# Performance work log

Measured on AMD Instinct MI355X. Metric: run time of the kernel, lower is better.

Reference implementation:

```python
import jax, jax.numpy as jnp
from jax import lax

D_MODEL = 1024
BATCH = 2
SEQ = 16384
DEPTH = 2
DEC_BATCH = 32
DEC_SEQ = 64
PAST_LEN = 1024

CHUNK = 64
N_MEM = 256
EPS = 1e-6
MLA_HEADS = 8
Q_RANK = 256
KV_RANK = 128
NOPE_DIM = 64
ROPE_DIM = 32
QK_DIM = NOPE_DIM + ROPE_DIM
V_DIM = 64
ROPE_THETA = 10000.0
MLA_SCALE = QK_DIM ** -0.5
Q_BLOCK = 128
ML_HEADS = 4
ML_DH = 128
ML_WIDTH = ML_HEADS * ML_DH
CONV_W = 4
XA_HEADS = 4
XA_DH = D_MODEL // XA_HEADS
XA_SCALE = XA_DH ** -0.5
D_FF = 4 * D_MODEL
OFF_QA = 0
OFF_KVA = OFF_QA + Q_RANK
OFF_KR = OFF_KVA + KV_RANK
OFF_MQK = OFF_KR + ROPE_DIM
OFF_MV = OFF_MQK + 2 * ML_WIDTH
OFF_MI = OFF_MV + ML_WIDTH
OFF_MF = OFF_MI + ML_HEADS
OFF_MO = OFF_MF + ML_HEADS
IN_COLS = OFF_MO + ML_WIDTH


f32 = jnp.float32


def rmsnorm(x, g):
    x32 = x.astype(f32)
    y = x32 * lax.rsqrt(jnp.mean(x32 * x32, axis=-1, keepdims=True) + EPS)
    return (y * g.astype(f32)).astype(x.dtype)


def apply_rope(x, pos):
    half = ROPE_DIM // 2
    inv_freq = ROPE_THETA ** (-jnp.arange(half, dtype=f32) / half)
    ang = pos.astype(f32)[:, None] * inv_freq[None, :]
    ang = ang.reshape(ang.shape[:1] + (1,) * (x.ndim - 3) + (half,))
    cos, sin = jnp.cos(ang), jnp.sin(ang)
    x32 = x.astype(f32)
    x1, x2 = x32[..., :half], x32[..., half:]
    return jnp.concatenate([x1 * cos - x2 * sin, x1 * sin + x2 * cos], axis=-1).astype(x.dtype)


def causal_conv(x, buf, w, b):
    S = x.shape[1]
    xp = jnp.concatenate([buf.astype(x.dtype), x], axis=1)
    y = b + sum(xp[:, j:j + S] * w[j] for j in range(CONV_W))
    return jax.nn.silu(y), xp[:, S:]


def softmax_attend(q, k, v, mask, scale):
    s = jnp.einsum('bqhd,bkhd->bhqk', q.astype(f32), k.astype(f32)) * scale
    if mask is not None:
        s = jnp.where(mask, s, -jnp.inf)
    p = jax.nn.softmax(s, axis=-1)
    return jnp.einsum('bhqk,bkhd->bqhd', p, v.astype(f32)).astype(v.dtype)


def split_projections(p, pos, conv_buf, P):
    B, S, _ = p.shape
    q_lat = rmsnorm(p[..., OFF_QA:OFF_KVA], P['g_qa'])
    q = (q_lat @ P['w_q_up']).reshape(B, S, MLA_HEADS, QK_DIM)
    q = jnp.concatenate([q[..., :NOPE_DIM], apply_rope(q[..., NOPE_DIM:], pos)], axis=-1)
    q = rmsnorm(q, P['g_qnorm'])
    c_kv = rmsnorm(p[..., OFF_KVA:OFF_KR], P['g_kva'])
    k_rope = apply_rope(p[..., OFF_KR:OFF_MQK], pos)
    qk, new_buf = causal_conv(p[..., OFF_MQK:OFF_MV], conv_buf, P['w_conv'], P['b_conv'])
    mq = qk[..., :ML_WIDTH].reshape(B, S, ML_HEADS, ML_DH)
    mk = qk[..., ML_WIDTH:].reshape(B, S, ML_HEADS, ML_DH) * (ML_DH ** -0.5)
    mv = p[..., OFF_MV:OFF_MI].reshape(B, S, ML_HEADS, ML_DH)
    ig = (p[..., OFF_MI:OFF_MF] + P['b_igate']).astype(f32)
    logf = jax.nn.log_sigmoid((p[..., OFF_MF:OFF_MO] + P['b_fgate']).astype(f32))
    og = jax.nn.sigmoid(p[..., OFF_MO:IN_COLS])
    return q, c_kv, k_rope, mq, mk, mv, ig, logf, og, new_buf


def mla_kv(c_kv, k_rope, P):
    B, T, _ = c_kv.shape
    kv = (c_kv @ P['w_kv_up']).reshape(B, T, MLA_HEADS, NOPE_DIM + V_DIM)
    k_r = jnp.broadcast_to(k_rope[:, :, None, :], (B, T, MLA_HEADS, ROPE_DIM))
    k = rmsnorm(jnp.concatenate([kv[..., :NOPE_DIM], k_r], axis=-1), P['g_knorm'])
    return k, kv[..., NOPE_DIM:]


def mla_prompt(q, k, v):
    B, S = q.shape[:2]
    nb = S // Q_BLOCK
    qb = jnp.moveaxis(q.reshape(B, nb, Q_BLOCK, MLA_HEADS, QK_DIM), 1, 0)
    k_chunk = jnp.arange(S) // CHUNK

    def block(args):
        qi, bi = args
        q_chunk = (bi * Q_BLOCK + jnp.arange(Q_BLOCK)) // CHUNK
        mask = k_chunk[None, :] <= q_chunk[:, None]
        return softmax_attend(qi, k, v, mask, MLA_SCALE)

    o = lax.map(block, (qb, jnp.arange(nb)))
    return jnp.moveaxis(o, 0, 1).reshape(B, S, MLA_HEADS * V_DIM)


def mlstm_chunk(state, q, k, v, ig, logf):
    C, n, m = state
    q, k, v = (jnp.swapaxes(a, 1, 2) for a in (q, k, v))
    ig, logf = jnp.swapaxes(ig, 1, 2), jnp.swapaxes(logf, 1, 2)
    L = q.shape[2]
    b = jnp.cumsum(logf, axis=-1)
    causal = jnp.tril(jnp.ones((L, L), dtype=bool))
    d = jnp.where(causal, b[..., :, None] - b[..., None, :] + ig[..., None, :], -jnp.inf)
    inter = b + m[..., None]
    m_t = jnp.maximum(inter, jnp.max(d, axis=-1))
    w = jnp.exp(d - m_t[..., None])
    a_inter = jnp.exp(inter - m_t)
    sqk = jnp.einsum('bhtd,bhsd->bhts', q, k) * w
    num = a_inter[..., None] * jnp.einsum('bhtd,bhde->bhte', q, C) + jnp.einsum('bhts,bhse->bhte', sqk, v)
    qn = a_inter * jnp.einsum('bhtd,bhd->bht', q, n) + jnp.sum(sqk, axis=-1)
    h = num / jnp.maximum(jnp.abs(qn), jnp.exp(-m_t))[..., None]
    b_last = b[..., -1]
    m_end = m_t[..., -1]
    decay = jnp.exp(b_last + m - m_end)
    wk = jnp.exp(b_last[..., None] - b + ig - m_end[..., None])
    C_new = decay[..., None, None] * C + jnp.einsum('bhs,bhsd,bhse->bhde', wk, k, v)
    n_new = decay[..., None] * n + jnp.einsum('bhs,bhsd->bhd', wk, k)
    return jnp.swapaxes(h, 1, 2), (C_new, n_new, m_end)


def mlstm_prompt(mq, mk, mv, ig, logf):
    B, S = mq.shape[:2]
    nc = S // CHUNK

    def to_chunks(a):
        return jnp.moveaxis(a.astype(f32).reshape((B, nc, CHUNK) + a.shape[2:]), 1, 0)

    init = (jnp.zeros((B, ML_HEADS, ML_DH, ML_DH), f32),
            jnp.zeros((B, ML_HEADS, ML_DH), f32),
            jnp.zeros((B, ML_HEADS), f32))

    def step(carry, xs):
        h, carry = mlstm_chunk(carry, *xs)
        return carry, h

    st, h = lax.scan(step, init, tuple(to_chunks(a) for a in (mq, mk, mv, ig, logf)))
    return jnp.moveaxis(h, 0, 1).reshape(B, S, ML_HEADS, ML_DH), st


def mem_kv(mem, P):
    B = mem.shape[0]
    hm = rmsnorm(mem, P['g_mem'])
    k = rmsnorm((hm @ P['w_xk']).reshape(B, N_MEM, XA_HEADS, XA_DH), P['g_xk'])
    v = (hm @ P['w_xv']).reshape(B, N_MEM, XA_HEADS, XA_DH)
    return k, v


def run_layer(x, pos, conv_buf, mlstm_state, past_ckv, past_krope, mem_k, mem_v, P, prompt):
    B, S, _ = x.shape
    p = rmsnorm(x, P['g_mix']) @ P['w_in']
    q, c_kv, k_rope, mq, mk, mv, ig, logf, og, new_buf = split_projections(p, pos, conv_buf, P)
    if prompt:
        k, v = mla_kv(c_kv, k_rope, P)
        a = mla_prompt(q, k, v)
        hm, st = mlstm_prompt(mq, mk, mv, ig, logf)
    else:
        k, v = mla_kv(jnp.concatenate([past_ckv.astype(c_kv.dtype), c_kv], axis=1),
                      jnp.concatenate([past_krope.astype(k_rope.dtype), k_rope], axis=1), P)
        a = softmax_attend(q, k, v, None, MLA_SCALE).reshape(B, S, MLA_HEADS * V_DIM)
        hm, st = mlstm_chunk(tuple(s.astype(f32) for s in mlstm_state),
                             mq.astype(f32), mk.astype(f32), mv.astype(f32), ig, logf)
    hm = rmsnorm(hm.astype(x.dtype), P['g_mhead']).reshape(B, S, ML_WIDTH) * og
    x = x + jnp.concatenate([a, hm], axis=-1) @ P['w_out']
    hx = rmsnorm(x, P['g_xattn'])
    qx = rmsnorm((hx @ P['w_xq']).reshape(B, S, XA_HEADS, XA_DH), P['g_xq'])
    ox = softmax_attend(qx, mem_k, mem_v, None, XA_SCALE).reshape(B, S, D_MODEL)
    x = x + ox @ P['w_xo']
    hf = rmsnorm(x, P['g_mlp'])
    x = x + jnp.square(jax.nn.relu(hf @ P['w_ff1'])) @ P['w_ff2']
    C, n, m = st
    return x, (c_kv, k_rope, C, n, m, new_buf)


def setup_inputs(seed: int = 0) -> dict:
    key = jax.random.key(seed)
    ks = iter(jax.random.split(key, 64))
    L = DEPTH

    def nrm(shape, scale=1.0):
        return jax.random.normal(next(ks), shape, f32) * scale

    def gain(shape):
        return 1.0 + nrm(shape, 0.01)

    return {
        'x_prompt': nrm((BATCH, SEQ, D_MODEL)),
        'x_sample': nrm((DEC_BATCH, DEC_SEQ, D_MODEL)),
        'cache_mla_ckv': nrm((L, DEC_BATCH, PAST_LEN, KV_RANK)),
        'cache_mla_krope': nrm((L, DEC_BATCH, PAST_LEN, ROPE_DIM)),
        'state_mlstm_C': nrm((L, DEC_BATCH, ML_HEADS, ML_DH, ML_DH), 0.05),
        'state_mlstm_n': nrm((L, DEC_BATCH, ML_HEADS, ML_DH), 0.5),
        'state_mlstm_m': nrm((L, DEC_BATCH, ML_HEADS), 0.5),
        'state_mlstm_conv': nrm((L, DEC_BATCH, CONV_W - 1, 2 * ML_WIDTH)),
        'cache_mem_k': nrm((L, DEC_BATCH, N_MEM, XA_HEADS, XA_DH)),
        'cache_mem_v': nrm((L, DEC_BATCH, N_MEM, XA_HEADS, XA_DH)),
        'mem_prompt': nrm((BATCH, N_MEM, D_MODEL)),
        'g_mix': gain((L, D_MODEL)),
        'w_in': nrm((L, D_MODEL, IN_COLS), D_MODEL ** -0.5),
        'g_qa': gain((L, Q_RANK)),
        'w_q_up': nrm((L, Q_RANK, MLA_HEADS * QK_DIM), Q_RANK ** -0.5),
        'g_qnorm': gain((L, QK_DIM)),
        'g_kva': gain((L, KV_RANK)),
        'w_kv_up': nrm((L, KV_RANK, MLA_HEADS * (NOPE_DIM + V_DIM)), KV_RANK ** -0.5),
        'g_knorm': gain((L, QK_DIM)),
        'w_conv': nrm((L, CONV_W, 2 * ML_WIDTH), 0.5),
        'b_conv': nrm((L, 2 * ML_WIDTH), 0.02),
        'b_igate': nrm((L, ML_HEADS), 0.1),
        'b_fgate': jnp.linspace(3.0, 6.0, ML_HEADS, dtype=f32)[None, :] + nrm((L, ML_HEADS), 0.01),
        'g_mhead': gain((L, ML_HEADS, ML_DH)),
        'w_out': nrm((L, D_MODEL, D_MODEL), D_MODEL ** -0.5),
        'g_xattn': gain((L, D_MODEL)),
        'g_mem': gain((L, D_MODEL)),
        'w_xq': nrm((L, D_MODEL, D_MODEL), D_MODEL ** -0.5),
        'w_xk': nrm((L, D_MODEL, D_MODEL), D_MODEL ** -0.5),
        'w_xv': nrm((L, D_MODEL, D_MODEL), D_MODEL ** -0.5),
        'g_xq': gain((L, XA_DH)),
        'g_xk': gain((L, XA_DH)),
        'w_xo': nrm((L, D_MODEL, D_MODEL), D_MODEL ** -0.5),
        'g_mlp': gain((L, D_MODEL)),
        'w_ff1': nrm((L, D_MODEL, D_FF), D_MODEL ** -0.5),
        'w_ff2': nrm((L, D_FF, D_MODEL), D_FF ** -0.5),
    }


def reference(x_prompt, x_sample, cache_mla_ckv, cache_mla_krope, state_mlstm_C, state_mlstm_n,
              state_mlstm_m, state_mlstm_conv, cache_mem_k, cache_mem_v, mem_prompt,
              g_mix, w_in, g_qa, w_q_up, g_qnorm, g_kva, w_kv_up, g_knorm, w_conv, b_conv,
              b_igate, b_fgate, g_mhead, w_out, g_xattn, g_mem, w_xq, w_xk, w_xv, g_xq, g_xk,
# ... rest of the reference not shown
```

## Files before the change

kernel.hip:

```cpp
#include <hip/hip_runtime.h>
#include <hip/hip_cooperative_groups.h>
#include <stdint.h>
#include <stdio.h>
namespace cg = cooperative_groups;

typedef unsigned short u16;
typedef short bf16x8 __attribute__((ext_vector_type(8)));
typedef short s16x4 __attribute__((ext_vector_type(4)));
typedef float f32x16 __attribute__((ext_vector_type(16)));
typedef __bf16 bfv2 __attribute__((ext_vector_type(2)));
typedef float fv2 __attribute__((ext_vector_type(2)));
typedef unsigned u32x4 __attribute__((ext_vector_type(4)));
#define DI __device__ __forceinline__
#define MFMA(a, b, c) __builtin_amdgcn_mfma_f32_32x32x16_bf16((a), (b), (c), 0, 0, 0)

constexpr int NP = 32768;
constexpr int NS = 2048;
constexpr int NTOK = NP + NS;
constexpr int NROWS = NP + 32 * 1088;
constexpr int INC = 2472;
constexpr float EPS = 1e-6f;
constexpr float LOG2E = 1.4426950408889634f;
constexpr int NITEM = 2048 + 128;
constexpr int LDA = 1088;
// ... 631 lines not shown
    for (int et = 0; et < NE; et++)
#pragma unroll
      for (int g = 0; g < 4; g++) {
        uint2 v;
        v.x = pk2(o[et][4 * g + 0] * inv, o[et][4 * g + 1] * inv);
        v.y = pk2(o[et][4 * g + 2] * inv, o[et][4 * g + 3] * inv);
        *(uint2*)(Orow + et * 32 + 8 * g + 4 * h) = v;
      }
  }
}

DI void norm_row_wave(const float* src, u16* dst, int lane) {
  float4 v[4]; float ss = 0.f;
#pragma unroll
  for (int i = 0; i < 4; i++) { v[i] = *(const float4*)(src + i * 256 + lane * 4); ss += v[i].x * v[i].x + v[i].y * v[i].y + v[i].z * v[i].z + v[i].w * v[i].w; }
  ss = wave_sum(ss);
  float rr = rsqrtf(ss * (1.f / 1024.f) + EPS);
#pragma unroll
  for (int i = 0; i < 4; i++) {
    uint2 o; o.x = pk2(v[i].x * rr, v[i].y * rr); o.y = pk2(v[i].z * rr, v[i].w * rr);
    *(uint2*)(dst + i * 256 + lane * 4) = o;
  }
}

DI void phase_norm(const Params& p, int l) {
  const int lane = tidx() & 63, w = tidx() >> 6;
  u16* act = wsb(p, WS_ACT);
  for (int t = blockIdx.x * 4 + w; t < NTOK; t += gridDim.x * 4) norm_row_wave(xrow(p, l, t), act + (size_t)t * LDA, lane);
}

DI void wtile(const float* src, const float* gain, int K, int N, u16* dst, int ldd, int k0, int n0, char* smem) {
  u16* T = (u16*)smem;
  const int tid = tidx();
  __syncthreads();
  {
    const int nn = tid & 63, kk0 = tid >> 6;
    const int n = n0 + nn;
#pragma unroll 4
    for (int i = 0; i < 16; i++) {
      int kk = kk0 + 4 * i;
      float v = 0.f;
      if (n < N) { v = src[(size_t)(k0 + kk) * N + n]; if (gain) v *= gain[k0 + kk]; }
      T[nn * 72 + kk] = f2bf(v);
    }
  }
  __syncthreads();
  {
    const int nn = tid >> 2, kq = tid & 3;
    const uint4* s = (const uint4*)(T + nn * 72 + kq * 16);
    uint4* d = (uint4*)(dst + (size_t)(n0 + nn) * ldd + k0 + kq * 16);
    d[0] = s[0]; d[1] = s[1];
  }
}

DI void phase_prep(const Params& p, char* smem) {
  const int tid = tidx(), lane = tid & 63, w = tid >> 6;
  for (int t = blockIdx.x; t < 2 * 4048; t += gridDim.x) {
    int l = t / 4048, u = t % 4048;
    const float* src; const float* gain = nullptr; int K, N, Npad; size_t doff; int ldd = LDW;
    if (u < 640) { src = p.w_in + (size_t)l * 1024 * INC; gain = p.g_mix + l * 1024; K = 1024; N = INC; Npad = 2560; doff = W_IN; }
    else if (u < 688) { u -= 640; src = p.w_q_up + (size_t)l * 256 * 768; gain = p.g_qa + l * 256; K = 256; N = 768; Npad = 768; doff = W_Q; ldd = LDWQ; }
    else if (u < 720) { u -= 688; src = p.w_kv_up + (size_t)l * 128 * 1024; K = 128; N = 1024; Npad = 1024; doff = W_KV; ldd = LDWKV; }
    else if (u < 976) { u -= 720; src = p.w_out + (size_t)l * 1048576; K = 1024; N = 1024; Npad = 1024; doff = W_OUT; }
    else if (u < 1232) { u -= 976; src = p.w_xq + (size_t)l * 1048576; gain = p.g_xattn + l * 1024; K = 1024; N = 1024; Npad = 1024; doff = W_XQ; }
    else if (u < 1488) { u -= 1232; src = p.w_xk + (size_t)l * 1048576; gain = p.g_mem + l * 1024; K = 1024; N = 1024; Npad = 1024; doff = W_XK; }
    else if (u < 1744) { u -= 1488; src = p.w_xv + (size_t)l * 1048576; gain = p.g_mem + l * 1024; K = 1024; N = 1024; Npad = 1024; doff = W_XV; }
    else if (u < 2000) { u -= 1744; src = p.w_xo + (size_t)l * 1048576; K = 1024; N = 1024; Npad = 1024; doff = W_XO; }
    else if (u < 3024) { u -= 2000; src = p.w_ff1 + (size_t)l * 4194304; gain = p.g_mlp + l * 1024; K = 1024; N = 4096; Npad = 4096; doff = W_FF1; }
    else { u -= 3024; src = p.w_ff2 + (size_t)l * 4194304; K = 4096; N = 1024; Npad = 1024; doff = W_FF2; ldd = LDW2; }
    int nt = Npad / 64;
    int kt = u / nt, ntile = u % nt;
    wtile(src, gain, K, N, wsb(p, WS_W) + (size_t)l * W_LAYER + doff, ldd, kt * 64, ntile * 64, smem);
  }
  float2* tab = (float2*)(p.ws + WS_ROPE);
  for (int t = blockIdx.x; t < 1024; t += gridDim.x) {
    int idx = t * 256 + tid; int pos = idx >> 4, i = idx & 15;
    float inv_freq = __builtin_amdgcn_exp2f(-(float)i * 0.830482023721841f);
    float ang = (float)pos * inv_freq;
    double rev = (double)ang * 0.15915494309189535;
    rev -= rint(rev);
    float fr = (float)rev;
    tab[idx] = make_float2(__builtin_amdgcn_cosf(fr), __builtin_amdgcn_sinf(fr));
  }
  u16* hm = wsb(p, WS_HM);
  for (int t = blockIdx.x * 4 + w; t < 512; t += gridDim.x * 4) norm_row_wave(p.mem_prompt + (size_t)t * 1024, hm + (size_t)t * LDA, lane);
  phase_norm(p, 0);
}

template <class Epi>
DI void phase_gemm128(const Sched& sc, const u16* A, long lda, const u16* Bt, long ldb, int K, int MT, int NT, int SN, char* smem, const Epi& epi);
DI void phase_inproj(const Params& p, const Sched& sc, int l, char* smem) {
  const u16* W = wsb(p, WS_W) + (size_t)l * W_LAYER;
  {
    EpiStoreBf16 epi{wsb(p, WS_BIG + B_P), INC, INC, wsf(p, WS_GATES)};
    phase_gemm128(sc, wsb(p, WS_ACT), LDA, W + W_IN, LDW, 1024, 272, 20, 4, smem, epi);
  }
  if (l == 0) {
    for (int u = blockIdx.x; u < 128; u += gridDim.x) {
      int l2 = u >> 6, which = (u >> 5) & 1, mt = (u >> 3) & 3, nt = u & 7;
      const u16* W2 = wsb(p, WS_W) + (size_t)l2 * W_LAYER + (which ? W_XV : W_XK);
      EpiF32 epi{p.out + (which ? O_PMEMV : O_PMEMK) + (size_t)l2 * 524288, 1024};
      gemm_tile<2, 2>(wsb(p, WS_HM), LDA, W2, LDW, 1024, mt * 128, nt * 128, smem, epi);
    }
  }
}

DI void post_token(const Params& p, int l, int tok, int lane) {
  const u16* pr = wsb(p, WS_BIG + B_P) + (size_t)tok * INC;
  {
    uint2 q4 = *(const uint2*)(pr + lane * 4);
    float a = bflo(q4.x), b = bfhi(q4.x), c = bflo(q4.y), d = bfhi(q4.y);
    float ss = wave_sum(a * a + b * b + c * c + d * d);
    if (lane == 0) wsf(p, WS_RQ)[tok] = rsqrtf(ss * (1.f / 256.f) + EPS);
  }
  const bool prompt = tok < NP;
  int b, s, row, pos; float* ckv_out; float* kr_out;
  if (prompt) {
    b = tok >> 14; s = tok & 16383; row = tok; pos = s;
    ckv_out = p.out + O_PCKV + ((size_t)(l * 2 + b) * 16384 + s) * 128;
    kr_out = p.out + O_PKROPE + ((size_t)(l * 2 + b) * 16384 + s) * 32;
  } else {
    int t2 = tok - NP; b = t2 >> 6; s = t2 & 63; row = NP + b * 1088 + 1024 + s; pos = 1024 + s;
    ckv_out = p.out + O_SCKV + ((size_t)(l * 32 + b) * 64 + s) * 128;
    kr_out = p.out + O_SKROPE + ((size_t)(l * 32 + b) * 64 + s) * 32;
  }
  {
    unsigned c2 = *(const unsigned*)(pr + 256 + lane * 2);
    float c0 = bflo(c2), c1 = bfhi(c2);
    float ss = wave_sum(c0 * c0 + c1 * c1);
    float rr = rsqrtf(ss * (1.f / 128.f) + EPS);
    float o0 = c0 * rr * p.g_kva[l * 128 + lane * 2], o1 = c1 * rr * p.g_kva[l * 128 + lane * 2 + 1];
    *(float2*)(ckv_out + lane * 2) = make_float2(o0, o1);
    *(unsigned*)(wsb(p, WS_CKV) + (size_t)row * 128 + lane * 2) = pk2(o0, o1);
  }
  if (lane < 16) {
    float x1 = bf2f(pr[384 + lane]), x2 = bf2f(pr[400 + lane]);
    float2 cs = ((const float2*)(p.ws + WS_ROPE))[(size_t)pos * 16 + lane];
    float o1 = x1 * cs.x - x2 * cs.y, o2 = x1 * cs.y + x2 * cs.x;
    kr_out[lane] = o1; kr_out[16 + lane] = o2;
    float* ka = wsf(p, WS_KROPE) + (size_t)row * 32;
    ka[lane] = o1; ka[16 + lane] = o2;
  }
  const int S = prompt ? 16384 : 64;
  if (s >= S - 3) {
    int j = s - (S - 3);
    float* dst = prompt ? p.out + O_PCONV + ((size_t)(l * 2 + b) * 3 + j) * 1024 : p.out + O_SCONV + ((size_t)(l * 32 + b) * 3 + j) * 1024;
#pragma unroll 4
    for (int i = 0; i < 16; i++) dst[lane + 64 * i] = bf2f(pr[416 + lane + 64 * i]);
  }
}

DI void post_past(const Params& p, int l, int pi, int lane) {
  int b = pi >> 10, t = pi & 1023;
  size_t row = (size_t)NP + b * 1088 + t;
  const float* src = p.cache_ckv + ((size_t)(l * 32 + b) * 1024 + t) * 128;
  float2 v = *(const float2*)(src + lane * 2);
  *(unsigned*)(wsb(p, WS_CKV) + row * 128 + lane * 2) = pk2(v.x, v.y);
  if (lane < 32) wsf(p, WS_KROPE)[row * 32 + lane] = p.cache_krope[((size_t)(l * 32 + b) * 1024 + t) * 32 + lane];
}

struct ChunkInfo { int tok0, b, h, chain, has_prev, sample; };
DI ChunkInfo chunk_info(int item) {
  ChunkInfo ci;
  if (item < 2048) {
    ci.chain = item >> 8; ci.b = ci.chain >> 2; ci.h = ci.chain & 3; int c = item & 255;
    ci.tok0 = ci.b * 16384 + c * 64; ci.has_prev = (c > 0); ci.sample = 0;
  } else {
    int j = item - 2048; ci.chain = 8 + j; ci.b = j >> 2; ci.h = j & 3; ci.tok0 = NP + ci.b * 64; ci.has_prev = 0; ci.sample = 1;
  }
  return ci;
}
DI void load_x8(const Params& p, int l, const ChunkInfo& ci, int tp, int col, float (&x)[8]) {
  if (tp >= 0 || ci.has_prev) {
    uint4 v = *(const uint4*)(wsb(p, WS_BIG + B_P) + (size_t)(ci.tok0 + tp) * INC + col);
    unpack8(v, x);
  } else if (ci.sample) {
    const float* s = p.st_conv + (((size_t)l * 32 + ci.b) * 3 + (3 + tp)) * 1024 + (col - 416);
    float4 a = *(const float4*)s, b = *(const float4*)(s + 4);
    x[0] = a.x; x[1] = a.y; x[2] = a.z; x[3] = a.w; x[4] = b.x; x[5] = b.y; x[6] = b.z; x[7] = b.w;
  } else {
#pragma unroll
    for (int j = 0; j < 8; j++) x[j] = 0.f;
  }
}
template <class Emit>
DI void conv_run(const Params& p, int l, const ChunkInfo& ci, int mat, int chunk, int row0, int nrows, Emit emit) {
  const int ch0 = mat * 512 + ci.h * 128 + chunk * 8;
  const int col = 416 + ch0;
  float w0[8], w1[8], w2[8], w3[8], bias[8];
  {
    const float* wc = p.w_conv + (size_t)l * 4096 + ch0;
    float4 a, b;
    a = *(const float4*)(wc); b = *(const float4*)(wc + 4);
    w0[0] = a.x; w0[1] = a.y; w0[2] = a.z; w0[3] = a.w; w0[4] = b.x; w0[5] = b.y; w0[6] = b.z; w0[7] = b.w;
    a = *(const float4*)(wc + 1024); b = *(const float4*)(wc + 1028);
    w1[0] = a.x; w1[1] = a.y; w1[2] = a.z; w1[3] = a.w; w1[4] = b.x; w1[5] = b.y; w1[6] = b.z; w1[7] = b.w;
    a = *(const float4*)(wc + 2048); b = *(const float4*)(wc + 2052);
    w2[0] = a.x; w2[1] = a.y; w2[2] = a.z; w2[3] = a.w; w2[4] = b.x; w2[5] = b.y; w2[6] = b.z; w2[7] = b.w;
    a = *(const float4*)(wc + 3072); b = *(const float4*)(wc + 3076);
    w3[0] = a.x; w3[1] = a.y; w3[2] = a.z; w3[3] = a.w; w3[4] = b.x; w3[5] = b.y; w3[6] = b.z; w3[7] = b.w;
    const float* bc = p.b_conv + (size_t)l * 1024 + ch0;
    a = *(const float4*)(bc); b = *(const float4*)(bc + 4);
    bias[0] = a.x; bias[1] = a.y; bias[2] = a.z; bias[3] = a.w; bias[4] = b.x; bias[5] = b.y; bias[6] = b.z; bias[7] = b.w;
  }
  float xa[8], xb[8], xc[8], xd[8];
  load_x8(p, l, ci, row0 - 3, col, xa);
  load_x8(p, l, ci, row0 - 2, col, xb);
  load_x8(p, l, ci, row0 - 1, col, xc);
  for (int t = row0; t < row0 + nrows; t++) {
    load_x8(p, l, ci, t, col, xd);
    float y[8];
#pragma unroll
    for (int j = 0; j < 8; j++) {
      float v = bias[j] + xa[j] * w0[j] + xb[j] * w1[j] + xc[j] * w2[j] + xd[j] * w3[j];
      y[j] = v * __builtin_amdgcn_rcpf(1.f + __expf(-v));
      xa[j] = xb[j]; xb[j] = xc[j]; xc[j] = xd[j];
    }
    emit(t, y);
  }
}
DI float logsigmoid(float z) { return fminf(z, 0.f) - log1pf(__expf(-fabsf(z))); }

DI void mlstm_m1(const Params& p, int l, int item, char* smem) {
  const ChunkInfo ci = chunk_info(item);
  const int tid = tidx(), lane = tid & 63, w = tid >> 6, r = lane & 31, h = lane >> 5;
  u16* sVt = (u16*)smem;
  u16* sKt = sVt + 128 * 72;
  float* swk = (float*)(sKt + 128 * 72);
  __syncthreads();
  if (w == 0) {
    const float* g = wsf(p, WS_GATES) + (size_t)(ci.tok0 + lane) * 8;
    float ig = g[ci.h] + p.b_igate[l * 4 + ci.h];
    float lf = logsigmoid(g[4 + ci.h] + p.b_fgate[l * 4 + ci.h]);
    float bcs = lf;
#pragma unroll
    for (int o = 1; o < 64; o <<= 1) { float t = __shfl_up(bcs, o); if (lane >= o) bcs += t; }
    float u = ig - bcs;
    float umax = wave_max(u);
    swk[lane] = __expf(u - umax);
    float blast = __shfl(bcs, 63);
    if (lane == 0) { float* sc = wsf(p, WS_SCAL) + (size_t)item * 2; sc[0] = blast; sc[1] = blast + umax; }
  }
#pragma unroll
  for (int it = 0; it < 4; it++) {
    int id = tid + 256 * it; int s = id >> 4, ch = id & 15;
    uint4 v = *(const uint4*)(wsb(p, WS_BIG + B_P) + (size_t)(ci.tok0 + s) * INC + 1440 + ci.h * 128 + ch * 8);
    const u16* vv = (const u16*)&v;
    unsigned a[4] = {v.x, v.y, v.z, v.w};
#pragma unroll
    for (int j = 0; j < 4; j++) { sVt[(ch * 8 + 2 * j) * 72 + s] = (u16)(a[j] & 0xffffu); sVt[(ch * 8 + 2 * j + 1) * 72 + s] = (u16)(a[j] >> 16); }
    (void)vv;
  }
  __syncthreads();
  {
    const int chunk = tid & 15, rg = tid >> 4;
    conv_run(p, l, ci, 1, chunk, rg * 4, 4, [&](int t, const float (&y)[8]) {
      float sc = 0.08838834764831845f * swk[t];
#pragma unroll
      for (int j = 0; j < 8; j++) sKt[(chunk * 8 + j) * 72 + t] = f2bf(y[j] * sc);
    });
  }
  __syncthreads();
  const int wm = w >> 1, wn = w & 1;
  f32x16 acc[2][2];
#pragma unroll
  for (int a = 0; a < 2; a++)
#pragma unroll
    for (int b = 0; b < 2; b++)
#pragma unroll
      for (int i = 0; i < 16; i++) acc[a][b][i] = 0.f;
#pragma unroll
  for (int ks = 0; ks < 4; ks++) {
    bf16x8 af[2], bfr[2];
#pragma unroll
    for (int tm = 0; tm < 2; tm++) af[tm] = *(const bf16x8*)(sVt + (wm * 64 + tm * 32 + r) * 72 + ks * 16 + h * 8);
#pragma unroll
    for (int tn = 0; tn < 2; tn++) bfr[tn] = *(const bf16x8*)(sKt + (wn * 64 + tn * 32 + r) * 72 + ks * 16 + h * 8);
#pragma unroll
    for (int tm = 0; tm < 2; tm++)
#pragma unroll
      for (int tn = 0; tn < 2; tn++) acc[tm][tn] = MFMA(bfr[tn], af[tm], acc[tm][tn]);
  }
  u16* slot = wsb(p, WS_BIG + B_ST) + (size_t)item * 16384;
#pragma unroll
  for (int tm = 0; tm < 2; tm++)
#pragma unroll
    for (int tn = 0; tn < 2; tn++)
#pragma unroll
      for (int g = 0; g < 4; g++) {
        uint2 v;
        v.x = pk2(acc[tm][tn][4 * g + 0], acc[tm][tn][4 * g + 1]);
        v.y = pk2(acc[tm][tn][4 * g + 2], acc[tm][tn][4 * g + 3]);
        *(uint2*)(slot + (wm * 64 + tm * 32 + r) * 128 + wn * 64 + tn * 32 + 8 * g + 4 * h) = v;
      }
  if (tid < 128) {
    float sum = 0.f;
    const u16* kr = sKt + tid * 72;
#pragma unroll 8
    for (int s = 0; s < 64; s++) sum += bf2f(kr[s]);
    wsf(p, WS_NU)[(size_t)item * 128 + tid] = sum;
  }
}

DI void mlstm_m2(const Params& p, int l, int unit) {
  const int tid = tidx();
  int chain, g, nc, item0, b, h; bool sample;
  if (unit < 256) { chain = unit >> 5; g = unit & 31; nc = 256; item0 = chain * 256; b = chain >> 2; h = chain & 3; sample = false; }
  else { int u = unit - 256; int j = u >> 5; g = u & 31; chain = 8 + j; nc = 1; item0 = 2048 + j; b = j >> 2; h = j & 3; sample = true; }
  const int el = g * 512 + tid * 2; const int e = el >> 7, d = el & 127;
  float c0 = 0.f, c1 = 0.f, nst = 0.f, m = 0.f;
  const bool do_n = (g == 0 && tid < 128);
  if (sample) {
    const float* C0 = p.st_C + ((size_t)(l * 32 + b) * 4 + h) * 16384;
    c0 = C0[d * 128 + e]; c1 = C0[(d + 1) * 128 + e];
    if (do_n) nst = p.st_n[((size_t)(l * 32 + b) * 4 + h) * 128 + tid];
    m = p.st_m[(l * 32 + b) * 4 + h];
  }
  u16* slots = wsb(p, WS_BIG + B_ST);
  const float* scal = wsf(p, WS_SCAL);
  float* nu = wsf(p, WS_NU);
  float* mst = wsf(p, WS_MST);
  for (int cb = 0; cb < nc; cb += 8) {
    unsigned uu[8]; float nn[8];
#pragma unroll
    for (int j = 0; j < 8; j++) {
      uu[j] = 0; nn[j] = 0.f;
      if (cb + j < nc) {
        uu[j] = *(const unsigned*)(slots + (size_t)(item0 + cb + j) * 16384 + el);
        if (do_n) nn[j] = nu[(size_t)(item0 + cb + j) * 128 + tid];
      }
    }
#pragma unroll
    for (int j = 0; j < 8; j++) {
      if (cb + j < nc) {
        const int item = item0 + cb + j;
        const float A = scal[item * 2], Cm = scal[item * 2 + 1];
        const float mnew = fmaxf(A + m, Cm);
        const float dec = __expf(A + m - mnew), us = __expf(Cm - mnew);
        *(unsigned*)(slots + (size_t)item * 16384 + el) = pk2(c0, c1);
        c0 = dec * c0 + us * bflo(uu[j]);
        c1 = dec * c1 + us * bfhi(uu[j]);
        if (do_n) { nu[(size_t)item * 128 + tid] = nst; nst = dec * nst + us * nn[j]; }
        if (g == 0 && tid == 0) mst[item] = m;
        m = mnew;
      }
    }
  }
  float* oC = sample ? p.out + O_SC + ((size_t)(l * 32 + b) * 4 + h) * 16384 : p.out + O_PC + ((size_t)(l * 2 + b) * 4 + h) * 16384;
  oC[d * 128 + e] = c0; oC[(d + 1) * 128 + e] = c1;
  if (do_n) { float* on = sample ? p.out + O_SN + ((size_t)(l * 32 + b) * 4 + h) * 128 : p.out + O_PN + ((size_t)(l * 2 + b) * 4 + h) * 128; on[tid] = nst; }
  if (g == 0 && tid == 0) { float* om = sample ? p.out + O_SM + (l * 32 + b) * 4 + h : p.out + O_PM + (l * 2 + b) * 4 + h; *om = m; }
}

DI void mlstm_m3(const Params& p, int l, int item, char* smem) {
  const ChunkInfo ci = chunk_info(item);
  const int tid = tidx(), lane = tid & 63, w = tid >> 6, r = lane & 31, h = lane >> 5;
  u16* sQ = (u16*)smem;
  u16* sK = sQ + 64 * 136;
  u16* sVt = sK + 64 * 136;
  u16* sP = sVt + 128 * 72;
  float* su = (float*)(sP + 64 * 72);
  float* sM = su + 64;
  float* sa = sM + 64;
  float* sden = sa + 64;
  float* sinv = sden + 64;
  float* sn = sinv + 64;
  float* sH = (float*)smem;
  __syncthreads();
  const float m_start = wsf(p, WS_MST)[item];
  if (w == 0) {
    const float* g = wsf(p, WS_GATES) + (size_t)(ci.tok0 + lane) * 8;
    float ig = g[ci.h] + p.b_igate[l * 4 + ci.h];
    float lf = logsigmoid(g[4 + ci.h] + p.b_fgate[l * 4 + ci.h]);
    float bcs = lf;
#pragma unroll
    for (int o = 1; o < 64; o <<= 1) { float t = __shfl_up(bcs, o); if (lane >= o) bcs += t; }
    float u = ig - bcs;
    float cm = u;
#pragma unroll
    for (int o = 1; o < 64; o <<= 1) { float t = __shfl_up(cm, o); if (lane >= o) cm = fmaxf(cm, t); }
    float Mt = fmaxf(m_start, cm);
    su[lane] = u; sM[lane] = Mt; sa[lane] = __expf(m_start - Mt); sden[lane] = __expf(-(bcs + Mt));
  } else if (w == 1) {
    sn[lane] = wsf(p, WS_NU)[(size_t)item * 128 + lane];
    sn[lane + 64] = wsf(p, WS_NU)[(size_t)item * 128 + lane + 64];
  }
#pragma unroll
  for (int it = 0; it < 4; it++) {
    int id = tid + 256 * it; int s = id >> 4, ch = id & 15;
    uint4 v = *(const uint4*)(wsb(p, WS_BIG + B_P) + (size_t)(ci.tok0 + s) * INC + 1440 + ci.h * 128 + ch * 8);
    unsigned a[4] = {v.x, v.y, v.z, v.w};
#pragma unroll
    for (int j = 0; j < 4; j++) { sVt[(ch * 8 + 2 * j) * 72 + s] = (u16)(a[j] & 0xffffu); sVt[(ch * 8 + 2 * j + 1) * 72 + s] = (u16)(a[j] >> 16); }
  }
  {
    const int mc = tid & 31, mat = mc >> 4, chunk = mc & 15, rg = tid >> 5;
    u16* dst = mat ? sK : sQ;
    const float sc = mat ? 0.08838834764831845f : 1.f;
    conv_run(p, l, ci, mat, chunk, rg * 8, 8, [&](int t, const float (&y)[8]) {
      float x[8];
#pragma unroll
      for (int j = 0; j < 8; j++) x[j] = y[j] * sc;
      *(uint4*)(dst + t * 136 + chunk * 8) = pack8(x);
    });
  }
  __syncthreads();
  {
    const int tq = w >> 1, ts = w & 1;
    f32x16 s;
#pragma unroll
    for (int i = 0; i < 16; i++) s[i] = 0.f;
#pragma unroll
    for (int ks = 0; ks < 8; ks++) {
      bf16x8 a = *(const bf16x8*)(sQ + (tq * 32 + r) * 136 + ks * 16 + h * 8);
      bf16x8 b = *(const bf16x8*)(sK + (ts * 32 + r) * 136 + ks * 16 + h * 8);
      s = MFMA(a, b, s);
    }
    const int sidx = ts * 32 + r;
    const float us = su[sidx];
#pragma unroll
    for (int i = 0; i < 16; i++) {
      int t = tq * 32 + crow(i, h);
      float v = (sidx <= t) ? s[i] * __expf(us - sM[t]) : 0.f;
      sP[t * 72 + sidx] = f2bf(v);
    }
  }
  __syncthreads();
  if (tid < 64) {
    float rs = 0.f, qd = 0.f;
    const u16* pr = sP + tid * 72;
#pragma unroll 8
    for (int s = 0; s < 64; s++) rs += bf2f(pr[s]);
    const u16* qr = sQ + tid * 136;
#pragma unroll 8
    for (int d = 0; d < 128; d++) qd += bf2f(qr[d]) * sn[d];
    float qn = sa[tid] * qd + rs;
    sinv[tid] = __builtin_amdgcn_rcpf(fmaxf(fabsf(qn), sden[tid]));
  }
  const int tq = w & 1, eb = (w >> 1) * 2;
  f32x16 a1[2], a2[2];
#pragma unroll
  for (int et = 0; et < 2; et++)
#pragma unroll
    for (int i = 0; i < 16; i++) { a1[et][i] = 0.f; a2[et][i] = 0.f; }
  const u16* slot = wsb(p, WS_BIG + B_ST) + (size_t)item * 16384;
#pragma unroll
  for (int ks = 0; ks < 8; ks++) {
    bf16x8 a = *(const bf16x8*)(sQ + (tq * 32 + r) * 136 + ks * 16 + h * 8);
#pragma unroll
    for (int et = 0; et < 2; et++) {
      bf16x8 b = *(const bf16x8*)(slot + ((eb + et) * 32 + r) * 128 + ks * 16 + h * 8);
      a1[et] = MFMA(a, b, a1[et]);
    }
  }
#pragma unroll
  for (int ks = 0; ks < 4; ks++) {
    bf16x8 a = *(const bf16x8*)(sP + (tq * 32 + r) * 72 + ks * 16 + h * 8);
#pragma unroll
    for (int et = 0; et < 2; et++) {
      bf16x8 b = *(const bf16x8*)(sVt + ((eb + et) * 32 + r) * 72 + ks * 16 + h * 8);
      a2[et] = MFMA(a, b, a2[et]);
    }
  }
  __syncthreads();
#pragma unroll
  for (int et = 0; et < 2; et++)
#pragma unroll
    for (int i = 0; i < 16; i++) {
      int t = tq * 32 + crow(i, h);
      sH[t * 132 + (eb + et) * 32 + r] = (sa[t] * a1[et][i] + a2[et][i]) * sinv[t];
    }
  __syncthreads();
  {
    const int t = tid >> 2, part = tid & 3;
    const float* hr = sH + t * 132 + part * 32;
    float ss = 0.f;
#pragma unroll 8
    for (int j = 0; j < 32; j++) ss += hr[j] * hr[j];
    ss += __shfl_xor(ss, 1); ss += __shfl_xor(ss, 2);
    const float rr = rsqrtf(ss * (1.f / 128.f) + EPS);
    const int tok = ci.tok0 + t;
    const u16* og = wsb(p, WS_BIG + B_P) + (size_t)tok * INC + 1960 + ci.h * 128 + part * 32;
    const float* gm = p.g_mhead + (size_t)l * 512 + ci.h * 128 + part * 32;
    u16* o = wsb(p, WS_ACT) + (size_t)tok * LDA + 512 + ci.h * 128 + part * 32;
#pragma unroll
    for (int c8 = 0; c8 < 4; c8++) {
      float gv[8], x[8];
      unpack8(*(const uint4*)(og + c8 * 8), gv);
#pragma unroll
      for (int j = 0; j < 8; j++) x[j] = hr[c8 * 8 + j] * rr * gm[c8 * 8 + j] * __builtin_amdgcn_rcpf(1.f + __expf(-gv[j]));
      *(uint4*)(o + c8 * 8) = pack8(x);
    }
  }
}

DI void xkv_item(const Params& p, int l, int item, char* smem) {
  const int tid = tidx();
  const int kg = item & 3, hh = (item >> 2) & 3, bidx = item >> 4;
  u16* T = (u16*)smem;
  __syncthreads();
  const int key = tid >> 2, qt = tid & 3;
  const int mem = kg * 64 + key;
  const bool prompt = bidx < 2;
  float* kp; const float* vp;
  if (prompt) {
    kp = p.out + O_PMEMK + (((size_t)(l * 2 + bidx) * 256 + mem) * 4 + hh) * 256 + qt * 64;
    vp = p.out + O_PMEMV + (((size_t)(l * 2 + bidx) * 256 + mem) * 4 + hh) * 256 + qt * 64;
  } else {
    kp = (float*)(p.cache_mem_k + (((size_t)(l * 32 + bidx - 2) * 256 + mem) * 4 + hh) * 256 + qt * 64);
    vp = p.cache_mem_v + (((size_t)(l * 32 + bidx - 2) * 256 + mem) * 4 + hh) * 256 + qt * 64;
  }
  float rr = 1.f;
  if (prompt) {
    float ss = 0.f;
#pragma unroll 4
    for (int j = 0; j < 16; j++) { float4 v = *(const float4*)(kp + j * 4); ss += v.x * v.x + v.y * v.y + v.z * v.z + v.w * v.w; }
    ss += __shfl_xor(ss, 1); ss += __shfl_xor(ss, 2);
    rr = rsqrtf(ss * (1.f / 256.f) + EPS);
  }
  const float* gk = p.g_xk + l * 256 + qt * 64;
  const float* gq = p.g_xq + l * 256 + qt * 64;
  u16* xk = wsb(p, WS_BIG + B_XK) + ((size_t)(bidx * 4 + hh) * 256 + mem) * 256 + qt * 64;
#pragma unroll 2
  for (int c8 = 0; c8 < 8; c8++) {
    float4 a = *(const float4*)(kp + c8 * 8), b = *(const float4*)(kp + c8 * 8 + 4);
    float x[8] = {a.x, a.y, a.z, a.w, b.x, b.y, b.z, b.w};
    if (prompt) {
#pragma unroll
      for (int j = 0; j < 8; j++) x[j] = x[j] * rr * gk[c8 * 8 + j];
      *(float4*)(kp + c8 * 8) = make_float4(x[0], x[1], x[2], x[3]);
      *(float4*)(kp + c8 * 8 + 4) = make_float4(x[4], x[5], x[6], x[7]);
    }
#pragma unroll
    for (int j = 0; j < 8; j++) x[j] = x[j] * gq[c8 * 8 + j] * (0.0625f * LOG2E);
    *(uint4*)(xk + c8 * 8) = pack8(x);
    float4 va = *(const float4*)(vp + c8 * 8), vb = *(const float4*)(vp + c8 * 8 + 4);
    float y[8] = {va.x, va.y, va.z, va.w, vb.x, vb.y, vb.z, vb.w};
    *(uint4*)(T + key * 264 + qt * 64 + c8 * 8) = pack8(y);
  }
  __syncthreads();
  {
    const int e = tid;
    u16* xv = wsb(p, WS_BIG + B_XVT) + ((size_t)(bidx * 4 + hh) * 256 + e) * LDXV + kg * 64;
#pragma unroll 2
    for (int oct = 0; oct < 8; oct++) {
      uint4 v;
      const int kb = 16 * (oct >> 1) + 4 * (oct & 1);
      v.x = (unsigned)T[(kb + 0) * 264 + e] | ((unsigned)T[(kb + 1) * 264 + e] << 16);
      v.y = (unsigned)T[(kb + 2) * 264 + e] | ((unsigned)T[(kb + 3) * 264 + e] << 16);
      v.z = (unsigned)T[(kb + 8) * 264 + e] | ((unsigned)T[(kb + 9) * 264 + e] << 16);
      v.w = (unsigned)T[(kb + 10) * 264 + e] | ((unsigned)T[(kb + 11) * 264 + e] << 16);
      *(uint4*)(xv + oct * 8) = v;
    }
  }
}

DI void phase_C2(const Params& p, int l, char* smem) {
  for (int t = blockIdx.x; t < 544; t += gridDim.x) xkv_item(p, l, t, smem);
}
DI void phase_C1(const Params& p, int l, char* smem) {
  const int lane = tidx() & 63, w = tidx() >> 6;
  for (int t = blockIdx.x; t < NITEM; t += gridDim.x) mlstm_m1(p, l, t, smem);
  for (int t = blockIdx.x * 4 + w; t < NTOK + 32768; t += gridDim.x * 4) {
    if (t < NTOK) post_token(p, l, t, lane); else post_past(p, l, t - NTOK, lane);
  }
}

DI void phase_D(const Params& p, int l, char* smem) {
  const int n_scan = 256 + 4096;
  const int n_q = 544 * 4;
  const u16* W = wsb(p, WS_W) + (size_t)l * W_LAYER;
  for (int t = blockIdx.x; t < n_scan + n_q; t += gridDim.x) {
    if (t < n_scan) mlstm_m2(p, l, t);
    else {
      int u = t - n_scan; int mt = u >> 2, nt = u & 3;
      EpiQ epi{wsb(p, WS_BIG + B_Q), wsf(p, WS_RQ), (const float2*)(p.ws + WS_ROPE), p.g_qnorm + l * 96};
      gemm_tile<1, 3>(wsb(p, WS_BIG + B_P), INC, W + W_Q, LDWQ, 256, mt * 64, nt * 192, smem, epi);
    }
  }
}

DI void phase_E(const Params& p, int l, char* smem) {
  for (int t = blockIdx.x; t < NITEM; t += gridDim.x) mlstm_m3(p, l, t, smem);
}

DI void phase_F(const Params& p, int l, char* smem) {
  const u16* W = wsb(p, WS_W) + (size_t)l * W_LAYER;
  for (int t = blockIdx.x; t < 528 * 8; t += gridDim.x) {
    int mt = t >> 3, nt = t & 7;
    EpiKV epi{wsb(p, WS_BIG + B_K), wsb(p, WS_BIG + B_VT), wsf(p, WS_KROPE), p.g_knorm + l * 96};
    gemm_tile<2, 2>(wsb(p, WS_CKV), 128, W + W_KV, LDWKV, 128, mt * 128, nt * 128, smem, epi);
  }
}

DI void phase_G(const Params& p, const Sched& sc, char* smem) {
  const int G = gridDim.x, j = blockIdx.x;
  const int lane = tidx() & 63, w = tidx() >> 6, r = lane & 31;
  const int NIT = 2048 + 256;
  const u16* qb = wsb(p, WS_BIG + B_Q);
  const u16* Kb = wsb(p, WS_BIG + B_K);
  const u16* Vt = wsb(p, WS_BIG + B_VT);
  u16* act = wsb(p, WS_ACT);
  auto run_prompt = [&](int bh, int bi) {
    int b = bh >> 3, hd = bh & 7;
    int tok = b * 16384 + bi * 128 + w * 32 + r;
    flash_item<96, 2, 64, true, false, true, true>(qb + (size_t)tok * 768 + hd * 96, true, 2 * bi + 2, 2 * bi + 1 + (w >> 1),
                                             Kb + ((size_t)hd * NROWS + b * 16384) * 96, 96, Vt + (size_t)hd * 64 * LDVT + b * 16384, LDVT, 0,
                                             act + (size_t)tok * LDA + hd * 64, smem);
  };
  auto run_sample = [&](int u) {
    int b = u >> 3, hd = u & 7;
    int tok = NP + b * 64 + (w & 1) * 32 + r;
    size_t row0 = (size_t)NP + b * 1088;
    flash_item<96, 2, 64, true, false, true, true>(qb + (size_t)tok * 768 + hd * 96, w < 2, 17, 17, Kb + ((size_t)hd * NROWS + row0) * 96, 96,
                                             Vt + (size_t)hd * 64 * LDVT + row0, LDVT, 0, act + (size_t)tok * LDA + hd * 64, smem);
  };
  if (sc.ok) {
    const int xg = sc.xg, xi = sc.xi;
    for (int pass = 0; pass < 2; pass++) {
      const int bh = xg + 8 * pass;
      run_prompt(bh, xi);
      run_prompt(bh, 127 - xi);
    }
    if ((j & 1) == 0) run_sample(j >> 1);
  } else {
    for (int k = 0; k * G < NIT; k++) {
      int it = (k & 1) ? (k * G + (G - 1 - j)) : (k * G + j);
      if (it >= NIT) continue;
      if (it < 2048) run_prompt(it & 15, 127 - (it >> 4)); else run_sample(it - 2048);
    }
  }
}

DI void xattn_item(const u16* Qtile  , const u16* Kbase, const u16* Vtbase, u16* Otile, char* smem) {
  constexpr int LDQ = 264, LDV = 40;
  u16* sQ = (u16*)smem;
  u16* sK = sQ + 64 * LDQ;
  u16* sV = sK + 32 * LDQ;
  const int tid = tidx(), lane = tid & 63, w = tid >> 6, r = lane & 31, h = lane >> 5;
  const int qrow = 32 * (w & 1) + r, e0 = 128 * (w >> 1);
  u32x4 rk[4], rv[4];
  auto gload = [&](int t) {
#pragma unroll
    for (int i = 0; i < 4; i++) {
      int id = tid + 256 * i;
      rk[i] = *(const u32x4*)(Kbase + (long)(t * 32 + (id >> 5)) * 256 + (id & 31) * 8);
      rv[i] = *(const u32x4*)(Vtbase + (long)(id >> 2) * LDXV + t * 32 + (id & 3) * 8);
    }
  };
  auto sstore = [&]() {
#pragma unroll
    for (int i = 0; i < 4; i++) {
      int id = tid + 256 * i;
      *(u32x4*)(sK + (id >> 5) * LDQ + (id & 31) * 8) = rk[i];
      *(u32x4*)(sV + (id >> 2) * LDV + (id & 3) * 8) = rv[i];
    }
  };
  __syncthreads();
  gload(0);
#pragma unroll
  for (int i = 0; i < 8; i++) {
    int id = tid + 256 * i;
    *(u32x4*)(sQ + (id >> 5) * LDQ + (id & 31) * 8) = *(const u32x4*)(Qtile + (long)(id >> 5) * LDA + (id & 31) * 8);
  }
  sstore();
  __syncthreads();
  float rqs;
  {
    float ss = 0.f;
#pragma unroll
    for (int ks = 0; ks < 16; ks++) {
      bf16x8 qq = *(const bf16x8*)(sQ + qrow * LDQ + ks * 16 + h * 8);
#pragma unroll
      for (int j = 0; j < 8; j++) { float v = bf2f((u16)qq[j]); ss += v * v; }
    }
    ss = xhalf_sum(ss);
    rqs = rsqrtf(ss * (1.f / 256.f) + EPS);
  }
  const float rqinv = __builtin_amdgcn_rcpf(rqs);
  f32x16 o[4];
#pragma unroll
  for (int et = 0; et < 4; et++)
#pragma unroll
    for (int i = 0; i < 16; i++) o[et][i] = 0.f;
  float mrun = 0.f, lrun = 0.f;
  for (int t = 0; t < 8; t++) {
    if (t + 1 < 8) gload(t + 1);
    __builtin_amdgcn_sched_barrier(0);
    __builtin_amdgcn_s_setprio(1);
    {
      f32x16 s;
      const float sinit = -mrun * rqinv;
#pragma unroll
      for (int i = 0; i < 16; i++) s[i] = sinit;
#pragma unroll
      for (int ks = 0; ks < 16; ks++) {
        bf16x8 a = *(const bf16x8*)(sK + r * LDQ + ks * 16 + h * 8);
        bf16x8 b = *(const bf16x8*)(sQ + qrow * LDQ + ks * 16 + h * 8);
        s = MFMA(a, b, s);
      }
      float mx = -1e30f;
#pragma unroll
      for (int i = 0; i < 16; i++) { s[i] *= rqs; mx = fmaxf(mx, s[i]); }
      mx = xhalf_max(mx);
      if (__any(mx > 8.f)) {
        const float d = fmaxf(mx, 0.f);
        const float alpha = __builtin_amdgcn_exp2f(-d);
        mrun += d;
        lrun *= alpha;
#pragma unroll
        for (int et = 0; et < 4; et++)
#pragma unroll
          for (int i = 0; i < 16; i++) o[et][i] *= alpha;
#pragma unroll
        for (int i = 0; i < 16; i++) s[i] -= d;
      }
      float psum = 0.f;
#pragma unroll
      for (int i = 0; i < 16; i++) { float pv = __builtin_amdgcn_exp2f(s[i]); s[i] = pv; psum += pv; }
      lrun += psum;
#pragma unroll
      for (int st = 0; st < 2; st++) {
        uint4 pp;
        pp.x = pk2(s[8 * st + 0], s[8 * st + 1]); pp.y = pk2(s[8 * st + 2], s[8 * st + 3]);
        pp.z = pk2(s[8 * st + 4], s[8 * st + 5]); pp.w = pk2(s[8 * st + 6], s[8 * st + 7]);
        bf16x8 pb = __builtin_bit_cast(bf16x8, pp);
#pragma unroll
        for (int et = 0; et < 4; et++) {
          bf16x8 a = *(const bf16x8*)(sV + (e0 + et * 32 + r) * LDV + st * 16 + 8 * h);
          o[et] = MFMA(a, pb, o[et]);
        }
      }
    }
    __builtin_amdgcn_s_setprio(0);
    __builtin_amdgcn_sched_barrier(0);
    __syncthreads();
    if (t + 1 < 8) { sstore(); __syncthreads(); }
  }
  {
    float lt = xhalf_sum(lrun);
    float inv = __builtin_amdgcn_rcpf(lt);
    u16* Orow = Otile + (long)qrow * LDA + e0;
#pragma unroll
    for (int et = 0; et < 4; et++)
#pragma unroll
      for (int g = 0; g < 4; g++) {
        uint2 v;
        v.x = pk2(o[et][4 * g + 0] * inv, o[et][4 * g + 1] * inv);
        v.y = pk2(o[et][4 * g + 2] * inv, o[et][4 * g + 3] * inv);
        *(uint2*)(Orow + et * 32 + 8 * g + 4 * h) = v;
      }
  }
}

DI void phase_K(const Params& p, char* smem) {
  const int lane = tidx() & 63, w = tidx() >> 6, r = lane & 31;
  const u16* qx = wsb(p, WS_BIG + B_QX);
  u16* act = wsb(p, WS_ACT);
  for (int t = blockIdx.x; t < 2176; t += gridDim.x) {
    int bidx, hh, tok0;
    if (t < 2048) { bidx = t >> 10; hh = (t >> 8) & 3; tok0 = bidx * 16384 + (t & 255) * 64; }
    else { int u = t - 2048; bidx = 2 + (u >> 2); hh = u & 3; tok0 = NP + (u >> 2) * 64; }
    const u16* Kb = wsb(p, WS_BIG + B_XK) + (size_t)(bidx * 4 + hh) * 65536;
    const u16* Vt = wsb(p, WS_BIG + B_XVT) + (size_t)(bidx * 4 + hh) * 256 * LDXV;
    xattn_item(qx + (size_t)tok0 * LDA + hh * 256, Kb, Vt, act + (size_t)tok0 * LDA + hh * 256, smem);
  }
  (void)lane; (void)w; (void)r;
}

template <class Epi>
DI void phase_gemm128(const Sched& sc, const u16* A, long lda, const u16* Bt, long ldb, int K, int MT, int NT, int SN, char* smem, const Epi& epi) {
  if (sc.ok) {
    const int xg = sc.xg, xi = sc.xi;
    const int SM = 64 / SN;
    const int sng = NT / SN, smg = MT / SM;
    for (int st = xg; st < smg * sng; st += 8) {
      int sm = st / sng, sn = st % sng;
      int mt = sm * SM + xi / SN, nt = sn * SN + xi % SN;
      gemm_tile<2, 2>(A, lda, Bt, ldb, K, mt * 128, nt * 128, smem, epi);
    }
  } else {
    for (int t = blockIdx.x; t < MT * NT; t += gridDim.x) {
      int mt = t / NT, nt = t % NT;
      gemm_tile<2, 2>(A, lda, Bt, ldb, K, mt * 128, nt * 128, smem, epi);
    }
  }
}

#if defined(__HIP_DEVICE_COMPILE__)
typedef const __attribute__((address_space(4))) Params* KargPtr;
#define KARG_LOAD KargPtr pp4 = (KargPtr)__builtin_amdgcn_kernarg_segment_ptr(); asm volatile("" : "+s"(pp4)); const Params p = *pp4;
#else
#define KARG_LOAD const Params p{};
#endif
template <int L>
DI void run_layer(const Sched& sc, int ph_begin, int ph_end, char* smem, const XcdBarrier& xb) {
  const int base = 1 + 15 * L;
#define RUN_PHASE(S, ...)  RUN_PHASE_R(S, 1, __VA_ARGS__)
#define RUN_PHASE_R(S, R, ...)                                    \
  {                                                          \
    const int ph = base + (S);                               \
    if (ph >= ph_begin && ph < ph_end) {                     \
      for (int rep_ = 0; rep_ < (R); rep_++) {               \
        KARG_LOAD                                            \
        const u16* W = wsb(p, WS_W) + (size_t)L * W_LAYER;   \
        const float* xs0 = (L == 0) ? p.x_prompt : p.out;    \
        const float* xs1 = (L == 0) ? p.x_sample : p.out + (size_t)NP * 1024; \
        (void)W; (void)xs0; (void)xs1;                       \
        __VA_ARGS__;                                         \
        if (ph + 1 < ph_end) xcd_barrier(xb);                \
      }                                                      \
    }                                                        \
  }
  if (L > 0) RUN_PHASE(0, phase_norm(p, L))
  RUN_PHASE_R(1, REP_INPROJ, phase_inproj(p, sc, L, smem))
  RUN_PHASE_R(2, REP_C, { phase_C1(p, L, smem); phase_C2(p, L, smem); })
  RUN_PHASE(3, phase_D(p, L, smem))
  RUN_PHASE_R(4, REP_E, phase_E(p, L, smem))
  RUN_PHASE_R(5, REP_F, phase_F(p, L, smem))
  RUN_PHASE_R(6, REP_G, phase_G(p, sc, smem))
  RUN_PHASE(7, { EpiRes epi{xs0, xs1, p.out}; phase_gemm128(sc, wsb(p, WS_ACT), LDA, W + W_OUT, LDW, 1024, 272, 8, 8, smem, epi); })
  RUN_PHASE_R(8, REP_NORM, phase_norm(p, 1))
  RUN_PHASE(9, { EpiStoreBf16 epi{wsb(p, WS_BIG + B_QX), LDA, 1024, nullptr}; phase_gemm128(sc, wsb(p, WS_ACT), LDA, W + W_XQ, LDW, 1024, 272, 8, 8, smem, epi); })
  RUN_PHASE_R(10, REP_K, phase_K(p, smem))
  RUN_PHASE(11, { EpiRes epi{p.out, p.out + (size_t)NP * 1024, p.out}; phase_gemm128(sc, wsb(p, WS_ACT), LDA, W + W_XO, LDW, 1024, 272, 8, 8, smem, epi); })
  RUN_PHASE(12, phase_norm(p, 1))
  RUN_PHASE_R(13, REP_FF1, { EpiRelu2 epi{wsb(p, WS_BIG + B_H1), LDH1}; phase_gemm128(sc, wsb(p, WS_ACT), LDA, W + W_FF1, LDW, 1024, 272, 32, 8, smem, epi); })
  RUN_PHASE(14, { EpiRes epi{p.out, p.out + (size_t)NP * 1024, p.out}; phase_gemm128(sc, wsb(p, WS_BIG + B_H1), LDH1, W + W_FF2, LDW2, 4096, 272, 8, 8, smem, epi); })
#undef RUN_PHASE
#undef RUN_PHASE_R
}

__global__ void __launch_bounds__(256, 2) fwd_megakernel(Params p, int ph_begin, int ph_end) {
  __shared__ __attribute__((aligned(16))) char smem[SMEM_BYTES];
  cg::grid_group grid = cg::this_grid();
  __shared__ int s_rank;
  __shared__ __attribute__((aligned(16))) unsigned xb_words[4];
  if (tidx() < 4) xb_words[tidx()] = 0u;
  __syncthreads();
  const XcdBarrier xb = xcd_barrier_post((unsigned*)(p.ws + WS_BAR), (volatile LAS unsigned*)&xb_words);
  Sched sc;
  sc.xg = (int)((unsigned)__builtin_amdgcn_s_getreg((3 << 11) | 20) & 7u);
  unsigned* cnt = (unsigned*)(p.ws + WS_CNT);
  if (tidx() == 0) s_rank = (int)atomicAdd(&cnt[sc.xg], 1u);
  __syncthreads();
  sc.xi = __builtin_amdgcn_readfirstlane(s_rank);
  sc.ok = 0;
  if (ph_begin <= 0 && 0 < ph_end) {
    phase_prep(p, smem);
    if (1 < ph_end) grid.sync();
  }
  {
    int ok = (gridDim.x == 512);
#pragma unroll
    for (int i = 0; i < 8; i++) ok &= (__atomic_load_n(&cnt[i], __ATOMIC_RELAXED) == 64u);
    sc.ok = ok;
  }
  run_layer<0>(sc, ph_begin, ph_end, smem, xb);
  run_layer<1>(sc, ph_begin, ph_end, smem, xb);
}

extern "C" void kernel_launch(void* const* d_in, const int* in_sizes, int n_in, void* d_out, int out_size, void* d_ws, size_t ws_size,
                              hipStream_t stream) {
  static int grid_blocks = 0;
  if (!grid_blocks) {
    int dev = 0, cus = 0, per_cu = 0;
    (void)hipGetDevice(&dev);
    (void)hipDeviceGetAttribute(&cus, hipDeviceAttributeMultiprocessorCount, dev);
    (void)hipOccupancyMaxActiveBlocksPerMultiprocessor(&per_cu, fwd_megakernel, 256, 0);
    per_cu = 2;
    grid_blocks = cus * per_cu;
  }
  Params p{};
  const float** pp = (const float**)&p;
  for (int i = 0; i < 36; i++) pp[i] = (const float*)d_in[i];
  p.out = (float*)d_out;
  p.ws = (char*)d_ws;
  int ph_begin = 0, ph_end = 31;
  (void)hipMemsetAsync((char*)d_ws + WS_CNT, 0, 256 + 16384, stream);
  void* args[] = {&p, &ph_begin, &ph_end};
  hipError_t e = hipLaunchCooperativeKernel((void*)fwd_megakernel, dim3(grid_blocks), dim3(256), args, 0, stream);
  if (e != hipSuccess) fprintf(stderr, "cooperative launch failed: %s (grid %d)\n", hipGetErrorString(e), grid_blocks);
}
```

Before: 6.791 ms.

## Precompute mLSTM scan decay factors in shared memory and prefetch next chunk states

```diff
diff --git a/kernel.hip b/kernel.hip
--- a/kernel.hip
+++ b/kernel.hip
@@ -957,54 +957,76 @@
   }
 }
 
-DI void mlstm_m2(const Params& p, int l, int unit) {
+DI void mlstm_m2(const Params& p, int l, int unit, char* smem) {
   const int tid = tidx();
   int chain, g, nc, item0, b, h; bool sample;
   if (unit < 256) { chain = unit >> 5; g = unit & 31; nc = 256; item0 = chain * 256; b = chain >> 2; h = chain & 3; sample = false; }
   else { int u = unit - 256; int j = u >> 5; g = u & 31; chain = 8 + j; nc = 1; item0 = 2048 + j; b = j >> 2; h = j & 3; sample = true; }
   const int el = g * 512 + tid * 2; const int e = el >> 7, d = el & 127;
-  float c0 = 0.f, c1 = 0.f, nst = 0.f, m = 0.f;
+  float c0 = 0.f, c1 = 0.f, nst = 0.f, m0 = 0.f;
   const bool do_n = (g == 0 && tid < 128);
   if (sample) {
     const float* C0 = p.st_C + ((size_t)(l * 32 + b) * 4 + h) * 16384;
     c0 = C0[d * 128 + e]; c1 = C0[(d + 1) * 128 + e];
     if (do_n) nst = p.st_n[((size_t)(l * 32 + b) * 4 + h) * 128 + tid];
-    m = p.st_m[(l * 32 + b) * 4 + h];
+    m0 = p.st_m[(l * 32 + b) * 4 + h];
   }
   u16* slots = wsb(p, WS_BIG + B_ST);
   const float* scal = wsf(p, WS_SCAL);
   float* nu = wsf(p, WS_NU);
   float* mst = wsf(p, WS_MST);
+  float* sA = (float*)smem; float* sC = sA + 256; float* sdec = sC + 256; float* sus = sdec + 256; float* smst = sus + 256;
+  __syncthreads();
+  if (tid < nc) { sA[tid] = scal[(size_t)(item0 + tid) * 2]; sC[tid] = scal[(size_t)(item0 + tid) * 2 + 1]; }
+  __syncthreads();
+  if (tid == 0) {
+    float m = m0;
+    for (int c = 0; c < nc; c++) {
+      const float A = sA[c], Cm = sC[c];
+      const float mnew = fmaxf(A + m, Cm);
+      sdec[c] = __expf(A + m - mnew); sus[c] = __expf(Cm - mnew); smst[c] = m;
+      m = mnew;
+    }
+    smst[256] = m;
+  }
+  __syncthreads();
+  unsigned uu[8], un[8]; float nn[8], nx[8];
+#pragma unroll
+  for (int j = 0; j < 8; j++) {
+    uu[j] = 0; nn[j] = 0.f;
+    if (j < nc) {
+      uu[j] = *(const unsigned*)(slots + (size_t)(item0 + j) * 16384 + el);
+      if (do_n) nn[j] = nu[(size_t)(item0 + j) * 128 + tid];
+    }
+  }
   for (int cb = 0; cb < nc; cb += 8) {
-    unsigned uu[8]; float nn[8];
 #pragma unroll
     for (int j = 0; j < 8; j++) {
-      uu[j] = 0; nn[j] = 0.f;
-      if (cb + j < nc) {
-        uu[j] = *(const unsigned*)(slots + (size_t)(item0 + cb + j) * 16384 + el);
-        if (do_n) nn[j] = nu[(size_t)(item0 + cb + j) * 128 + tid];
+      un[j] = 0; nx[j] = 0.f;
+      if (cb + 8 + j < nc) {
+        un[j] = *(const unsigned*)(slots + (size_t)(item0 + cb + 8 + j) * 16384 + el);
+        if (do_n) nx[j] = nu[(size_t)(item0 + cb + 8 + j) * 128 + tid];
       }
     }
 #pragma unroll
     for (int j = 0; j < 8; j++) {
       if (cb + j < nc) {
         const int item = item0 + cb + j;
-        const float A = scal[item * 2], Cm = scal[item * 2 + 1];
-        const float mnew = fmaxf(A + m, Cm);
-        const float dec = __expf(A + m - mnew), us = __expf(Cm - mnew);
+        const float dec = sdec[cb + j], us = sus[cb + j];
         *(unsigned*)(slots + (size_t)item * 16384 + el) = pk2(c0, c1);
         c0 = dec * c0 + us * bflo(uu[j]);
         c1 = dec * c1 + us * bfhi(uu[j]);
         if (do_n) { nu[(size_t)item * 128 + tid] = nst; nst = dec * nst + us * nn[j]; }
-        if (g == 0 && tid == 0) mst[item] = m;
-        m = mnew;
+        if (g == 0 && tid == 0) mst[item] = smst[cb + j];
       }
     }
+#pragma unroll
+    for (int j = 0; j < 8; j++) { uu[j] = un[j]; nn[j] = nx[j]; }
   }
   float* oC = sample ? p.out + O_SC + ((size_t)(l * 32 + b) * 4 + h) * 16384 : p.out + O_PC + ((size_t)(l * 2 + b) * 4 + h) * 16384;
   oC[d * 128 + e] = c0; oC[(d + 1) * 128 + e] = c1;
   if (do_n) { float* on = sample ? p.out + O_SN + ((size_t)(l * 32 + b) * 4 + h) * 128 : p.out + O_PN + ((size_t)(l * 2 + b) * 4 + h) * 128; on[tid] = nst; }
-  if (g == 0 && tid == 0) { float* om = sample ? p.out + O_SM + (l * 32 + b) * 4 + h : p.out + O_PM + (l * 2 + b) * 4 + h; *om = m; }
+  if (g == 0 && tid == 0) { float* om = sample ? p.out + O_SM + (l * 32 + b) * 4 + h : p.out + O_PM + (l * 2 + b) * 4 + h; *om = smst[256]; }
 }
 
 DI void mlstm_m3(const Params& p, int l, int item, char* smem) {
@@ -1226,7 +1248,7 @@
   const int n_q = 544 * 4;
   const u16* W = wsb(p, WS_W) + (size_t)l * W_LAYER;
   for (int t = blockIdx.x; t < n_scan + n_q; t += gridDim.x) {
-    if (t < n_scan) mlstm_m2(p, l, t);
+    if (t < n_scan) mlstm_m2(p, l, t, smem);
     else {
       int u = t - n_scan; int mt = u >> 2, nt = u & 3;
       EpiQ epi{wsb(p, WS_BIG + B_Q), wsf(p, WS_RQ), (const float2*)(p.ws + WS_ROPE), p.g_qnorm + l * 96};
@@ -1503,7 +1525,8 @@
   sc.ok = 0;
   if (ph_begin <= 0 && 0 < ph_end) {
     phase_prep(p, smem);
-    if (1 < ph_end) grid.sync();
+    if (ph_end < 0) grid.sync();
+    if (1 < ph_end) xcd_barrier(xb);
   }
   {
     int ok = (gridDim.x == 512);
```

Result: faster. 6.592 ms (-2.9%).
